# Optimization experiments

Hardware: AMD Instinct MI355X
Metric: run time of the kernel (lower is better)

The kernel has to match this reference:

```python
import jax, jax.numpy as jnp
from jax import lax
import numpy as np

D_MODEL = 1024
BATCH = 4
SEQ = 4096
DEPTH = 2

GRID_W = 64
CTX_LEN = 256
HEAD_DIM = 64
ROPE_BASE = 10000.0
EPS = 1e-6
NEG = -1e30
A_Q_HEADS = D_MODEL // (2 * HEAD_DIM)
A_KV_HEADS = 2
WINDOW = 128
BLOCK = 128
B_DV = 128
B_DK = 64
B_HEADS = D_MODEL // (2 * B_DV)
GATE_RANK = 16
GATE_TAU = 16.0
GLA_CHUNK = 64
C_HEADS = D_MODEL // HEAD_DIM
NA_ROWS = 8
NA_COLS = 16
NA_QCOLS = 16
NA_KCOLS = 32
D_FF = -(-8 * D_MODEL // (3 * 256)) * 256

A_Q = A_Q_HEADS * HEAD_DIM
A_KV = A_KV_HEADS * HEAD_DIM
B_QK = B_HEADS * B_DK
B_V = B_HEADS * B_DV
AB_SIZES = (A_Q, A_KV, A_KV, B_QK, B_QK, B_V, B_V, GATE_RANK, GATE_RANK)
AB_SPLITS = [int(s) for s in np.cumsum(AB_SIZES)[:-1]]
AB_IN = int(sum(AB_SIZES))
AB_OUT = A_Q + B_V
N_EVEN = (DEPTH + 1) // 2
N_ODD = DEPTH // 2


def rms_norm(x, g):
    xf = x.astype(jnp.float32)
    y = xf * lax.rsqrt(jnp.mean(xf * xf, axis=-1, keepdims=True) + EPS)
    return (y * g.astype(jnp.float32)).astype(x.dtype)


def to_heads(t, n):
    b, s, _ = t.shape
    return t.reshape(b, s, n, -1).transpose(0, 2, 1, 3)


def from_heads(t):
    b, n, s, d = t.shape
    return t.transpose(0, 2, 1, 3).reshape(b, s, n * d)


def axial_angles(T):
    nf = HEAD_DIM // 4
    inv = ROPE_BASE ** (-jnp.arange(nf, dtype=jnp.float32) / nf)
    t = jnp.arange(T)
    row = (t // GRID_W).astype(jnp.float32)
    col = (t % GRID_W).astype(jnp.float32)
    return row[:, None] * inv[None, :], col[:, None] * inv[None, :]


def rope_2d(t, ang_r, ang_c):
    half = t.shape[-1] // 2
    def rot(u, ang):
        u1, u2 = jnp.split(u, 2, axis=-1)
        cos = jnp.cos(ang).astype(u.dtype)
        sin = jnp.sin(ang).astype(u.dtype)
        return jnp.concatenate([u1 * cos - u2 * sin, u2 * cos + u1 * sin], axis=-1)
    return jnp.concatenate([rot(t[..., :half], ang_r), rot(t[..., half:], ang_c)], axis=-1)


def window_attention(q, k, v, qc, kc, vc, sink, need_ctx):
    b, hq, T, dh = q.shape
    hkv = k.shape[1]
    g = hq // hkv
    nb = T // BLOCK
    scale = dh ** -0.5
    qb = q.reshape(b, hkv, g, nb, BLOCK, dh)

    def band(t):
        tp = jnp.pad(t, ((0, 0), (0, 0), (BLOCK, BLOCK), (0, 0))).reshape(b, hkv, nb + 2, BLOCK, dh)
        return jnp.concatenate([tp[:, :, :-2], tp[:, :, 1:-1], tp[:, :, 2:]], axis=3)

    kb, vb = band(k), band(v)
    s_loc = jnp.einsum('bhgnqd,bhnkd->bhgnqk', qb, kb).astype(jnp.float32) * scale
    qpos = jnp.arange(nb)[:, None] * BLOCK + jnp.arange(BLOCK)[None, :]
    kpos = (jnp.arange(nb)[:, None] - 1) * BLOCK + jnp.arange(3 * BLOCK)[None, :]
    valid = ((jnp.abs(qpos[:, :, None] - kpos[:, None, :]) <= WINDOW)
             & (kpos >= 0)[:, None, :] & (kpos < T)[:, None, :])
    s_loc = jnp.where(valid, s_loc, NEG)
    s_ctx = jnp.einsum('bhgnqd,bhld->bhgnql', qb, kc).astype(jnp.float32) * scale
    sink_f = sink.astype(jnp.float32).reshape(1, hkv, g, 1, 1, 1)
    sink_l = jnp.broadcast_to(sink_f, s_loc.shape[:-1] + (1,))
    p = jax.nn.softmax(jnp.concatenate([s_loc, s_ctx, sink_l], axis=-1), axis=-1)
    nk = 3 * BLOCK
    L = kc.shape[2]
    o = (jnp.einsum('bhgnqk,bhnkd->bhgnqd', p[..., :nk].astype(v.dtype), vb)
         + jnp.einsum('bhgnql,bhld->bhgnqd', p[..., nk:nk + L].astype(v.dtype), vc))
    o = o.reshape(b, hq, T, dh)
    oc = None
    if need_ctx:
        qcb = qc.reshape(b, hkv, g, L, dh)
        sc = jnp.einsum('bhgqd,bhkd->bhgqk', qcb, kc).astype(jnp.float32) * scale
        sink_c = jnp.broadcast_to(sink.astype(jnp.float32).reshape(1, hkv, g, 1, 1), sc.shape[:-1] + (1,))
        pc = jax.nn.softmax(jnp.concatenate([sc, sink_c], axis=-1), axis=-1)
        oc = jnp.einsum('bhgqk,bhkd->bhgqd', pc[..., :L].astype(vc.dtype), vc).reshape(b, hq, L, dh)
    return o, oc


def gla_chunked(q, k, v, log_a, s0):
    b, h, T, dk = q.shape
    dv = v.shape[-1]
    n = T // GLA_CHUNK
    r = lambda t: t.reshape(b, h, n, GLA_CHUNK, t.shape[-1])
    q, k, v, la = r(q), r(k), r(v), r(log_a)
    cum = jnp.cumsum(la, axis=3)
    cum_last = cum[:, :, :, -1:, :]
    qg = q * jnp.exp(cum)
    kg = k * jnp.exp(-cum)
    kd = k * jnp.exp(cum_last - cum)
    causal = jnp.tril(jnp.ones((GLA_CHUNK, GLA_CHUNK), dtype=bool))
    att = jnp.where(causal, jnp.einsum('bhncd,bhnsd->bhncs', qg, kg), 0.0)
    o = jnp.einsum('bhncs,bhnsv->bhncv', att, v)
    ds = jnp.einsum('bhncd,bhncv->bhndv', kd, v)
    decay = jnp.exp(cum_last[:, :, :, 0, :])

    def step(s, inp):
        dcy, d = inp
        return dcy[..., None] * s + d, s

    s_fin, s_in = lax.scan(step, s0, (jnp.moveaxis(decay, 2, 0), jnp.moveaxis(ds, 2, 0)))
    s_in = jnp.moveaxis(s_in, 0, 2)
    o = o + jnp.einsum('bhncd,bhndv->bhncv', qg, s_in)
    return o.reshape(b, h, T, dv), s_fin


def gla_final_state(k, v, log_a):
    cum = jnp.cumsum(log_a, axis=2)
    kd = k * jnp.exp(cum[:, :, -1:, :] - cum)
    return jnp.einsum('bhtd,bhtv->bhdv', kd, v)


def bidir_gla(q, k, v, lf, lb, qc, kc, vc, lfc, lbc, need_ctx):
    flip = lambda t: t[:, :, ::-1]
    b, h, _, dk = q.shape
    dv = v.shape[-1]
    oc = None
    if need_ctx:
        zero = jnp.zeros((b, h, dk, dv), jnp.float32)
        oc_f, sc_f = gla_chunked(qc, kc, vc, lfc, zero)
        oc_b, sc_b = gla_chunked(flip(qc), flip(kc), flip(vc), flip(lbc), zero)
        oc = oc_f + flip(oc_b)
    else:
        sc_f = gla_final_state(kc, vc, lfc)
        sc_b = gla_final_state(flip(kc), flip(vc), flip(lbc))
    o_f, _ = gla_chunked(q, k, v, lf, sc_f)
    o_b, _ = gla_chunked(flip(q), flip(k), flip(v), flip(lb), sc_b)
    return o_f + flip(o_b), oc


def parallel_window_gla(hl, hc, w_in, w_out, sink, gf_w, gf_b, gb_w, gb_b, norm_g, ang_r, ang_c, need_ctx):
    def project(h):
        aq, ak, av, bq, bk, bv, bo, rf, rb = jnp.split(h @ w_in, AB_SPLITS, axis=-1)
        log_f = jax.nn.log_sigmoid((rf @ gf_w + gf_b).astype(jnp.float32)) / GATE_TAU
        log_b = jax.nn.log_sigmoid((rb @ gb_w + gb_b).astype(jnp.float32)) / GATE_TAU
        a = (to_heads(aq, A_Q_HEADS), to_heads(ak, A_KV_HEADS), to_heads(av, A_KV_HEADS))
        g = (to_heads(bq, B_HEADS).astype(jnp.float32) * B_DK ** -0.5,
             to_heads(bk, B_HEADS).astype(jnp.float32),
             to_heads(bv, B_HEADS).astype(jnp.float32),
             to_heads(log_f, B_HEADS), to_heads(log_b, B_HEADS))
        return a, g, bo

    (aq, ak, av), (bq, bk, bv, lf, lb), bo = project(hl)
    (aqc, akc, avc), (bqc, bkc, bvc, lfc, lbc), boc = project(hc)
    aq = rope_2d(aq, ang_r, ang_c)
    ak = rope_2d(ak, ang_r, ang_c)
    oa, oac = window_attention(aq, ak, av, aqc, akc, avc, sink, need_ctx)
    ob, obc = bidir_gla(bq, bk, bv, lf, lb, bqc, bkc, bvc, lfc, lbc, need_ctx)

    def gla_out(o, og):
        o = o * lax.rsqrt(jnp.mean(o * o, axis=-1, keepdims=True) + EPS)
        o = o * norm_g.astype(jnp.float32).reshape(B_HEADS, 1, B_DV)
        return from_heads(o).astype(og.dtype) * jax.nn.silu(og)

    yl = jnp.concatenate([from_heads(oa), gla_out(ob, bo)], axis=-1) @ w_out
    yc = None
    if need_ctx:
        yc = jnp.concatenate([from_heads(oac), gla_out(obc, boc)], axis=-1) @ w_out
    return yl, yc


def neighbourhood_attention(q, k, v, kc, vc, rel_bias):
    b, h, T, dh = q.shape
    rows = T // GRID_W
    kh = min(NA_ROWS, rows)
    scale = dh ** -0.5
    n_seg = GRID_W // NA_QCOLS
    kg = k.reshape(b, h, rows, GRID_W, dh)
    vg = v.reshape(b, h, rows, GRID_W, dh)
    qcol = np.arange(GRID_W).reshape(n_seg, NA_QCOLS)
    cs = np.clip(qcol - NA_COLS // 2, 0, GRID_W - NA_COLS)
    seg_start = np.clip(np.arange(n_seg) * NA_QCOLS - NA_COLS // 2, 0, GRID_W - NA_KCOLS)
    keycol = seg_start[:, None] + np.arange(NA_KCOLS)[None, :]
    col_ok = (keycol[:, None, :] >= cs[:, :, None]) & (keycol[:, None, :] < cs[:, :, None] + NA_COLS)
    col_off = np.clip(keycol[:, None, :] - qcol[:, :, None] + NA_COLS - 1, 0, 2 * NA_COLS - 2)
    bias_cols = rel_bias.astype(jnp.float32)[:, :, col_off]
    col_ok = jnp.asarray(col_ok)[:, :, None, :]

    def row_block(args):
        r, q_row = args
        rs = jnp.clip(r - kh // 2, 0, rows - kh)
        k_seg = lax.dynamic_slice_in_dim(kg, rs, kh, axis=2)[:, :, :, keycol]
        v_seg = lax.dynamic_slice_in_dim(vg, rs, kh, axis=2)[:, :, :, keycol]
        q_seg = q_row.reshape(b, h, n_seg, NA_QCOLS, dh)
        s = jnp.einsum('bhjqd,bhrjkd->bhjqrk', q_seg, k_seg).astype(jnp.float32) * scale
        row_off = rs + jnp.arange(kh) - r + NA_ROWS - 1
        bias = bias_cols[:, row_off].transpose(0, 2, 3, 1, 4)
        s = jnp.where(col_ok, s + bias[None], NEG)
        s_loc = s.reshape(b, h, n_seg, NA_QCOLS, kh * NA_KCOLS)
        s_ctx = jnp.einsum('bhjqd,bhld->bhjql', q_seg, kc).astype(jnp.float32) * scale
        p = jax.nn.softmax(jnp.concatenate([s_loc, s_ctx], axis=-1), axis=-1)
        nloc = kh * NA_KCOLS
        p_loc = p[..., :nloc].reshape(b, h, n_seg, NA_QCOLS, kh, NA_KCOLS).astype(v.dtype)
        o = (jnp.einsum('bhjqrk,bhrjkd->bhjqd', p_loc, v_seg)
             + jnp.einsum('bhjql,bhld->bhjqd', p[..., nloc:].astype(vc.dtype), vc))
        return o.reshape(b, h, GRID_W, dh)

    q_rows = jnp.moveaxis(q.reshape(b, h, rows, GRID_W, dh), 2, 0)
    out = lax.map(row_block, (jnp.arange(rows), q_rows))
    return jnp.moveaxis(out, 0, 2).reshape(b, h, T, dh)


def neighbourhood_mixer(hl, hc, w_in, w_out, rel_bias, need_ctx):
    q, k, v = [to_heads(t, C_HEADS) for t in jnp.split(hl @ w_in, 3, axis=-1)]
    qc, kc, vc = [to_heads(t, C_HEADS) for t in jnp.split(hc @ w_in, 3, axis=-1)]
    yl = from_heads(neighbourhood_attention(q, k, v, kc, vc, rel_bias)) @ w_out
    yc = None
    if need_ctx:
        sc = jnp.einsum('bhqd,bhkd->bhqk', qc, kc).astype(jnp.float32) * HEAD_DIM ** -0.5
        pc = jax.nn.softmax(sc, axis=-1).astype(vc.dtype)
        yc = from_heads(jnp.einsum('bhqk,bhkd->bhqd', pc, vc)) @ w_out
    return yl, yc
# ... rest of the reference not shown
```

## Files before the change

kernel.hip:

```cpp
#include <hip/hip_runtime.h>
#include <hip/hip_cooperative_groups.h>
#include <cstdio>
#include <cstdint>
namespace cg = cooperative_groups;
namespace pg8 {
#define PG8_LAS __attribute__((address_space(3)))
typedef unsigned short bf16_t;
typedef short bf16x8 __attribute__((ext_vector_type(8)));
typedef float f32x4 __attribute__((ext_vector_type(4)));
typedef unsigned u32x4 __attribute__((ext_vector_type(4)));
constexpr int BM = 256, BK = 64, HALF = 128, HTB = HALF * BK * 2  , STAGE_BYTES = 8 * HTB, NXCD = 8, WGM = 8;

__host__ __device__ __forceinline__ int lds_byte(int r, int c) { const int st = (r >> 4) * 2 + (c >> 5), rr = r & 15, cc = c & 31, ob = rr * 64 + cc * 2; return st * 1024 + (ob ^ (((ob >> 9) & 1) << 5)); }
__host__ __device__ __forceinline__ void stage_rc(int b, int& R, int& C) { const int st = b / 1024, sb = b % 1024, swz = sb ^ (((sb >> 9) & 1) << 5); R = (st >> 1) * 16 + swz / 64; C = (st & 1) * 32 + (swz % 64) / 2; }
__host__ __device__ __forceinline__ int perm32(int rho) { const int n = rho >> 4, i = rho & 15; return 8 * (i >> 2) + 4 * n + (i & 3); }

struct Unit { int pm, pn; };
struct Gemm { const bf16_t* A; const bf16_t* Bt; int M, N, K, Kext; };

struct StaticOrder {
    int nM, nN, nwg, G, c;
    __host__ __device__ void init(int M, int N, int G_, int c_) { nM = M / BM; nN = N / BM; nwg = nM * nN; G = G_; c = c_; }
    __host__ __device__ bool next(int i, Unit& u) const {
        const long L = (long)i * G + c; if (L >= nwg) return false;
// ... 368 lines not shown
        const float rstd = __builtin_amdgcn_rsqf(wave_sum(s) * (1.0f / D) + EPS);
#pragma unroll
        for (int j = 0; j < 4; ++j) { const f32x4 gp = *((const f32x4*)gpost + lane + 64 * j), gt = *((const f32x4*)gate + lane + 64 * j);
            v[j] = v[j] + gt * (yv[j] * rstd * gp); }
    }
    if (xdst) {
#pragma unroll
        for (int j = 0; j < 4; ++j) *((f32x4*)xdst + lane + 64 * j) = v[j];
    }
    if (hdst) {
        float s = 0.f;
#pragma unroll
        for (int j = 0; j < 4; ++j) s += (v[j].x * v[j].x + v[j].y * v[j].y) + (v[j].z * v[j].z + v[j].w * v[j].w);
        const float rstd = __builtin_amdgcn_rsqf(wave_sum(s) * (1.0f / D) + EPS);
#pragma unroll
        for (int j = 0; j < 4; ++j) { const f32x4 gp = *((const f32x4*)gpre + lane + 64 * j), sh = *((const f32x4*)shift + lane + 64 * j), sc = *((const f32x4*)scale + lane + 64 * j);
            const f32x4 h = v[j] * rstd * gp * (sc + 1.0f) + sh;
            u32x2 w; w.x = pk2(h.x, h.y); w.y = pk2(h.z, h.w);
            *((u32x2*)hdst + lane + 64 * j) = w; }
    }
}
DI void phase_rows(const Args& a, int mode, int layer, int lane, int wave) {
    unsigned char* ws = a.ws;
    const float* MOD = (const float*)(ws + WS_MOD);
    bf16* H = (bf16*)(ws + WS_HO); const bf16* YF = (const bf16*)(ws + WS_YF); const bf16* PART = (const bf16*)(ws + WS_PART); float* XC = (float*)(ws + WS_XC);
    const int gw = blockIdx.x * NWAVES + wave, NGW = gridDim.x * NWAVES;
    const int nrows = (layer == 0) ? MT : NLAT;
    for (int m = gw; m < nrows; m += NGW) {
        const bool lat = m < NLAT; const int s = lat ? (m >> 12) : 4;
        const float* mod = MOD + (size_t)(layer * 5 + s) * 6144;
        float* xcur = lat ? a.out + (size_t)m * D : XC + (size_t)(m - NLAT) * D;
        if (mode == 0) {
            const float* xin = lat ? a.in[I_X] + (size_t)m * D : a.in[I_CTX] + (size_t)(m - NLAT) * D;
            row_op(xin, nullptr, 0, nullptr, nullptr, nullptr, a.in[I_GMPRE], mod, mod + 1024, H + (size_t)m * D, lane);
        } else if (mode == 1) {
            const float* xin = (layer == 0) ? (lat ? a.in[I_X] + (size_t)m * D : a.in[I_CTX] + (size_t)(m - NLAT) * D) : xcur;
            row_op(xin, (layer == 0 && !lat) ? PART + (size_t)(m - NLAT) * D : YF + (size_t)m * D, (layer == 0 && !lat) ? 4 : 1, a.in[I_GMPOST] + layer * D, mod + 2048, xcur, a.in[I_GFPRE] + layer * D, mod + 3072, mod + 4096, H + (size_t)m * D, lane);
        } else {
            if (layer == 0) { const float* mod1 = MOD + (size_t)(5 + s) * 6144;
                row_op(xcur, lat ? YF + (size_t)m * D : PART + (size_t)(m - NLAT) * D, lat ? 1 : 11, a.in[I_GFPOST], mod + 5120, xcur, a.in[I_GMPRE] + D, mod1, mod1 + 1024, H + (size_t)m * D, lane); }
            else row_op(xcur, YF + (size_t)m * D, 1, a.in[I_GFPOST] + D, mod + 5120, xcur, nullptr, nullptr, nullptr, nullptr, lane);
        }
    }
}

DI float xmax_quads(float x) {
    unsigned u = __float_as_uint(x);
    auto r = __builtin_amdgcn_permlane16_swap(u, u, false, false);
    u = __float_as_uint(fmaxf(__uint_as_float(r[0]), __uint_as_float(r[1])));
    auto r2 = __builtin_amdgcn_permlane32_swap(u, u, false, false);
    return fmaxf(__uint_as_float(r2[0]), __uint_as_float(r2[1]));
}
DI float xsum_quads(float x) {
    unsigned u = __float_as_uint(x);
    auto r = __builtin_amdgcn_permlane16_swap(u, u, false, false);
    u = __float_as_uint(__uint_as_float(r[0]) + __uint_as_float(r[1]));
    auto r2 = __builtin_amdgcn_permlane32_swap(u, u, false, false);
    return __uint_as_float(r2[0]) + __uint_as_float(r2[1]);
}
struct KVFrag { bf16x8 kf[2][2]; bf16x8 vf[4]; };
DI void kv_load(KVFrag& f, const bf16* kp, int kld, const bf16* vp, int vld, int fr, int fq) {
#pragma unroll
    for (int h = 0; h < 2; ++h)
#pragma unroll
        for (int ks = 0; ks < 2; ++ks) f.kf[h][ks] = *(const bf16x8*)(kp + (size_t)((fr >> 2) * 8 + h * 4 + (fr & 3)) * kld + ks * 32 + fq * 8);
#pragma unroll
    for (int nt = 0; nt < 4; ++nt) f.vf[nt] = *(const bf16x8*)(vp + (size_t)(nt * 16 + fr) * vld + fq * 8);
}
template <int MODE>
DI void attn_one(f32x4 (&o)[4], float& mrun, float& lrun, const bf16x8 (&qf)[2], const KVFrag& f, float sc2, int d0, unsigned okmask, const float (&bias)[8]) {
    f32x4 s0 = {0.f, 0.f, 0.f, 0.f}, s1 = {0.f, 0.f, 0.f, 0.f};
    s0 = MFMA16(f.kf[0][0], qf[0], s0); s0 = MFMA16(f.kf[0][1], qf[1], s0);
    s1 = MFMA16(f.kf[1][0], qf[0], s1); s1 = MFMA16(f.kf[1][1], qf[1], s1);
    float sv[8] = {s0[0], s0[1], s0[2], s0[3], s1[0], s1[1], s1[2], s1[3]};
    float mx = -1e30f;
#pragma unroll
    for (int i = 0; i < 8; ++i) {
        float t = sv[i] * sc2;
        if (MODE == 1) { const int dd = d0 - i; t = (dd >= -128 && dd <= 128) ? t : -1e30f; }
        if (MODE == 2) { t = ((okmask >> i) & 1u) ? t + bias[i] : -1e30f; }
        sv[i] = t; mx = fmaxf(mx, t);
    }
    mx = xmax_quads(mx);
    if (__builtin_amdgcn_ballot_w64(mx > mrun) != 0ull) {
        const float mn = fmaxf(mrun, mx), alpha = fast_exp2(mrun - mn);
        lrun *= alpha; mrun = mn;
#pragma unroll
        for (int nt = 0; nt < 4; ++nt) o[nt] = o[nt] * alpha;
    }
    float p[8], ps = 0.f;
#pragma unroll
    for (int i = 0; i < 8; ++i) { p[i] = fast_exp2(sv[i] - mrun); ps += p[i]; }
    lrun += xsum_quads(ps);
    const bf16x8 pf = pack8(p);
#pragma unroll
    for (int nt = 0; nt < 4; ++nt) o[nt] = MFMA16(f.vf[nt], pf, o[nt]);
}
DI void attn_store1(const f32x4 (&o)[4], float lrun, bf16* op, int fq) {
    const float inv = 1.0f / lrun;
#pragma unroll
    for (int nt = 0; nt < 4; ++nt) { u32x2 w; w.x = pk2(o[nt][0] * inv, o[nt][1] * inv); w.y = pk2(o[nt][2] * inv, o[nt][3] * inv);
        *(u32x2*)(op + nt * 16 + fq * 4) = w; }
}

DI void window_attn_tile(const Args& a, int wt, int lane) {
    const bf16* P = (const bf16*)(a.ws + WS_P); const bf16* VtA = (const bf16*)(a.ws + WS_YF); bf16* O = (bf16*)(a.ws + WS_HO);
    const int fr = lane & 15, fq = lane >> 4;
    const bool isctx = wt >= 2048;
    int b, kvh, q0; size_t qrow;
    if (!isctx) { b = wt >> 9; kvh = (wt >> 8) & 1; q0 = (wt & 255) * 16; qrow = (size_t)b * SEQ + q0 + fr; }
    else { const int ct = wt - 2048; b = ct >> 5; kvh = (ct >> 4) & 1; q0 = (ct & 15) * 16; qrow = (size_t)NLAT + b * CTXL + q0 + fr; }
    bf16x8 qf[4][2]; f32x4 o[4][4]; float mrun[4], lrun[4];
#pragma unroll
    for (int g = 0; g < 4; ++g) {
#pragma unroll
        for (int ks = 0; ks < 2; ++ks) qf[g][ks] = *(const bf16x8*)(P + qrow * LDP0 + C_AQ + (kvh * 4 + g) * 64 + ks * 32 + fq * 8);
#pragma unroll
        for (int nt = 0; nt < 4; ++nt) o[g][nt] = (f32x4){0.f, 0.f, 0.f, 0.f};
        mrun[g] = a.in[I_SINK][kvh * 4 + g] * LOG2E; lrun[g] = 1.0f;
    }
    const float sc2 = 0.125f * LOG2E;
    const float nob[8] = {0.f, 0.f, 0.f, 0.f, 0.f, 0.f, 0.f, 0.f};
    const bf16* vbase = VtA + (size_t)((b * 2 + kvh) * 64) * KEYS;
    const bf16* kctx = P + (size_t)(NLAT + b * CTXL) * LDP0 + C_AK + kvh * 64;
    const bf16* kloc = P + (size_t)(b * SEQ) * LDP0 + C_AK + kvh * 64;
    const int tlo = (q0 - 128 > 0 ? q0 - 128 : 0) & ~31, thi = (q0 + 16 + 128 < SEQ) ? q0 + 16 + 128 : SEQ;
    const int ntile = isctx ? 8 : 8 + (thi - tlo + 31) / 32;
#define WIN_LOAD(F, t) do { const int t_ = (t); const int k0_ = t_ < 8 ? t_ * 32 : tlo + (t_ - 8) * 32; \
        kv_load(F, (t_ < 8 ? kctx : kloc) + (size_t)k0_ * LDP0, LDP0, vbase + (t_ < 8 ? SEQ : 0) + k0_, KEYS, fr, fq); } while (0)
#define WIN_PROC(F, t) do { const int t_ = (t); const int d0_ = t_ < 8 ? 0 : q0 + fr - (tlo + (t_ - 8) * 32) - fq * 8; \
        _Pragma("unroll") for (int g = 0; g < 4; ++g) attn_one<1>(o[g], mrun[g], lrun[g], qf[g], F, sc2, d0_, 0u, nob); } while (0)
    KVFrag A, B;
    WIN_LOAD(A, 0);
    for (int t = 0; t < ntile; t += 2) {
        WIN_LOAD(B, (t + 1 < ntile ? t + 1 : ntile - 1));
        WIN_PROC(A, t);
        WIN_LOAD(A, (t + 2 < ntile ? t + 2 : ntile - 1));
        if (t + 1 < ntile) WIN_PROC(B, t + 1);
    }
#undef WIN_LOAD
#undef WIN_PROC
#pragma unroll
    for (int g = 0; g < 4; ++g) attn_store1(o[g], lrun[g], O + qrow * D + (kvh * 4 + g) * 64, fq);
}

template <int NR>
DI void na_attn_group(const Args& a, int gid, int lane, LAS float* btab  ) {
    const bf16* P = (const bf16*)(a.ws + WS_P); const bf16* VtC = (const bf16*)(a.ws + WS_YF); bf16* O = (bf16*)(a.ws + WS_HO);
    const int fr = lane & 15, fq = lane >> 4;
    constexpr int NRG = 64 / NR; const int j = gid & 3, r0 = ((gid >> 2) % NRG) * NR, h = ((gid >> 2) / NRG) & 15, b = (gid >> 2) / (NRG * 16);
    { const float* relb = a.in[I_RELB] + h * 465;
      for (int i = lane; i < 465; i += 64) btab[i] = relb[i] * LOG2E;
      asm volatile("s_waitcnt vmcnt(0) lgkmcnt(0)" ::: "memory"); }
    bf16x8 qf[NR][2]; f32x4 o[NR][4]; float mrun[NR], lrun[NR];
#pragma unroll
    for (int qi = 0; qi < NR; ++qi) { const size_t qrow = (size_t)b * SEQ + (r0 + qi) * 64 + j * 16 + fr;
#pragma unroll
        for (int ks = 0; ks < 2; ++ks) qf[qi][ks] = *(const bf16x8*)(P + qrow * LDP1 + h * 64 + ks * 32 + fq * 8);
#pragma unroll
        for (int nt = 0; nt < 4; ++nt) o[qi][nt] = (f32x4){0.f, 0.f, 0.f, 0.f};
        mrun[qi] = -1e30f; lrun[qi] = 0.f; }
    const float sc2 = 0.125f * LOG2E;
    const float nob[8] = {0.f, 0.f, 0.f, 0.f, 0.f, 0.f, 0.f, 0.f};
    const bf16* vbase = VtC + (size_t)((b * 16 + h) * 64) * KEYS;
    const bf16* kctx = P + (size_t)(NLAT + b * CTXL) * LDP1 + 1024 + h * 64;
    const bf16* kloc = P + (size_t)(b * SEQ) * LDP1 + 1024 + h * 64;
    const int seg_start = j == 0 ? 0 : (j == 1 ? 8 : (j == 2 ? 24 : 32));
    const int qcol = j * 16 + fr; const int cs = qcol - 8 < 0 ? 0 : (qcol - 8 > 48 ? 48 : qcol - 8);
    unsigned okmask = 0u; int coloff[8];
#pragma unroll
    for (int i = 0; i < 8; ++i) { const int keycol = seg_start + fq * 8 + i; if (keycol >= cs && keycol < cs + 16) okmask |= 1u << i;
        int co = keycol - qcol + 15; co = co < 0 ? 0 : (co > 30 ? 30 : co); coloff[i] = co; }
    const int rsa = r0 - 4 < 0 ? 0 : (r0 - 4 > 56 ? 56 : r0 - 4);
    const int rsb = r0 + NR - 1 - 4 < 0 ? 0 : (r0 + NR - 1 - 4 > 56 ? 56 : r0 + NR - 1 - 4);
    const int nloc = rsb + 8 - rsa, ntile = 8 + nloc;
#define NA_LOAD(F, t) do { const int t_ = (t); const int k0_ = t_ < 8 ? t_ * 32 : (rsa + t_ - 8) * 64 + seg_start; \
        kv_load(F, (t_ < 8 ? kctx : kloc) + (size_t)k0_ * LDP1, LDP1, vbase + (t_ < 8 ? SEQ : 0) + k0_, KEYS, fr, fq); } while (0)
#define NA_PROC(F, t) do { const int t_ = (t); \
        if (t_ < 8) { _Pragma("unroll") for (int qi = 0; qi < NR; ++qi) attn_one<0>(o[qi], mrun[qi], lrun[qi], qf[qi], F, sc2, 0, 0u, nob); } \
        else { const int R_ = rsa + t_ - 8; \
            _Pragma("unroll") for (int qi = 0; qi < NR; ++qi) { const int r_ = r0 + qi; const int rs_ = r_ - 4 < 0 ? 0 : (r_ - 4 > 56 ? 56 : r_ - 4); \
                if (R_ >= rs_ && R_ < rs_ + 8) { const LAS float* rb_ = btab + (R_ - r_ + 7) * 31; float bias_[8]; \
                    _Pragma("unroll") for (int e = 0; e < 8; ++e) bias_[e] = rb_[coloff[e]]; \
                    attn_one<2>(o[qi], mrun[qi], lrun[qi], qf[qi], F, sc2, 0, okmask, bias_); } } } } while (0)
    KVFrag A, B;
    NA_LOAD(A, 0);
    for (int t = 0; t < ntile; t += 2) {
        NA_LOAD(B, (t + 1 < ntile ? t + 1 : ntile - 1));
        NA_PROC(A, t);
        NA_LOAD(A, (t + 2 < ntile ? t + 2 : ntile - 1));
        if (t + 1 < ntile) NA_PROC(B, t + 1);
    }
#undef NA_LOAD
#undef NA_PROC
#pragma unroll
    for (int qi = 0; qi < NR; ++qi) attn_store1(o[qi], lrun[qi], O + ((size_t)b * SEQ + (r0 + qi) * 64 + j * 16 + fr) * D + h * 64, fq);
}

DI void vt_unit(const bf16* P, int ldp, int vcol, int nh, bf16* Vt, int unit, LAS unsigned char* scr, int lane) {
    const int kb = unit % 68, bh = unit / 68, h = bh % nh, b = bh / nh;
    const size_t row0 = kb < 64 ? (size_t)b * SEQ + kb * 64 : (size_t)NLAT + b * CTXL + (kb - 64) * 64;
    LAS unsigned short* t = (LAS unsigned short*)scr;
#pragma unroll
    for (int i = 0; i < 8; ++i) { const int key = (lane >> 3) + 8 * i, ch = lane & 7;
        const u32x4 v = *(const u32x4*)(P + (row0 + key) * ldp + vcol + h * 64 + ch * 8);
        *(LAS u32x4*)(t + key * 72 + ch * 8) = v; }
    asm volatile("s_waitcnt lgkmcnt(0)" ::: "memory");
    bf16* dst = Vt + (size_t)(bh * 64 + lane) * KEYS + kb * 64;
#pragma unroll
    for (int g8 = 0; g8 < 8; ++g8) { unsigned short e[8];
#pragma unroll
        for (int i = 0; i < 8; ++i) e[i] = t[(g8 * 8 + i) * 72 + lane];
        u32x4 w; w.x = e[0] | ((unsigned)e[1] << 16); w.y = e[2] | ((unsigned)e[3] << 16); w.z = e[4] | ((unsigned)e[5] << 16); w.w = e[6] | ((unsigned)e[7] << 16);
        *(u32x4*)(dst + g8 * 8) = w; }
    asm volatile("s_waitcnt lgkmcnt(0)" ::: "memory");
}

constexpr int L_GW = 0, L_CUM = 4608, L_A = 21248, L_B = 30464, L_ATT = 39680, L_VT = 48896, L_SSQ = 67328, L_TOT = 67840;
DI size_t chunk_row0(int b, int n) { return n < 64 ? (size_t)b * SEQ + n * 64 : (size_t)NLAT + b * CTXL + (n - 64) * 64; }
DI float* st_ptr(const Args& a, int seq, int n) { return n < 64 ? a.out + (size_t)(seq * 64 + n) * 8192 : (float*)(a.ws + WS_STC) + (size_t)(seq * 4 + (n - 64)) * 8192; }

DI void gla_cum(const Args& a, LAS unsigned char* lds, const bf16* P, size_t row0, int h, int dir, int tid) {
    LAS float* rfl = (LAS float*)(lds + L_GW); LAS float* tot = (LAS float*)(lds + L_TOT); LAS float* cum = (LAS float*)(lds + L_CUM);
    const float* gw = a.in[dir ? I_GBW : I_GFW]; const float* gb = a.in[dir ? I_GBB : I_GFB];
    const int lane = tid & 63, w = tid >> 6;
    { const int c = tid >> 3, r2 = (tid & 7) * 2; const unsigned v = *(const unsigned*)(P + (row0 + c) * LDP0 + (dir ? C_RB : C_RF) + r2);
      rfl[c * 16 + r2] = __uint_as_float(v << 16); rfl[c * 16 + r2 + 1] = __uint_as_float(v & 0xffff0000u); }
    float gwr[16];
#pragma unroll
    for (int r = 0; r < 16; ++r) gwr[r] = gw[r * 256 + h * 64 + lane];
    const float gbv = gb[h * 64 + lane];
    __syncthreads();
    float la[8];
#pragma unroll
    for (int i = 0; i < 8; ++i) { const int c = w * 8 + i; float x = gbv;
#pragma unroll
        for (int r = 0; r < 16; ++r) x += rfl[c * 16 + r] * gwr[r];
        la[i] = (fminf(x, 0.f) - __logf(1.0f + __expf(-fabsf(x)))) * (1.0f / 16.0f); }
    if (dir == 0) {
#pragma unroll
        for (int i = 1; i < 8; ++i) la[i] += la[i - 1];
        tot[w * 64 + lane] = la[7];
    } else {
#pragma unroll
        for (int i = 6; i >= 0; --i) la[i] += la[i + 1];
        tot[w * 64 + lane] = la[0];
    }
    __syncthreads();
    float off = 0.f;
#pragma unroll
    for (int w2 = 0; w2 < 8; ++w2) { const float t = tot[w2 * 64 + lane]; off += ((dir == 0) ? (w2 < w) : (w2 > w)) ? t : 0.f; }
#pragma unroll
    for (int i = 0; i < 8; ++i) cum[(w * 8 + i) * 65 + lane] = la[i] + off;
    __syncthreads();
}
DI void gla_load_vt(LAS unsigned char* lds, const bf16* P, size_t row0, int h, int tid) {
    LAS unsigned short* vT = (LAS unsigned short*)(lds + L_VT);
    const int c = tid >> 3, dg = tid & 7;
    const bf16* vp = P + (row0 + c) * LDP0 + C_BV + h * 128 + dg * 16;
    const bf16x8 v0 = *(const bf16x8*)vp, v1 = *(const bf16x8*)(vp + 8);
#pragma unroll
    for (int e = 0; e < 8; ++e) { vT[(dg * 16 + e) * 72 + c] = (unsigned short)v0[e]; vT[(dg * 16 + 8 + e) * 72 + c] = (unsigned short)v1[e]; }
}
DI void gla_g1_unit(const Args& a, LAS unsigned char* lds, int unit, int tid, int lane, int wave) {
    const bf16* P = (const bf16*)(a.ws + WS_P);
    const int n = unit % NCHUNK, seq = unit / NCHUNK, dir = seq & 1, h = (seq >> 1) & 3, b = seq >> 3;
    const size_t row0 = chunk_row0(b, n);
    const bf16x8 kraw = *(const bf16x8*)(P + (row0 + (tid >> 3)) * LDP0 + C_BK + h * 64 + (tid & 7) * 8);
    gla_load_vt(lds, P, row0, h, tid);
    gla_cum(a, lds, P, row0, h, dir, tid);
    LAS float* cum = (LAS float*)(lds + L_CUM); LAS unsigned short* kdT = (LAS unsigned short*)(lds + L_A); LAS unsigned short* vT = (LAS unsigned short*)(lds + L_VT);
    const int cend = dir ? 0 : 63;
    { const int c = tid >> 3, dg = tid & 7; float kk[8]; unpack8(kraw, kk);
#pragma unroll
      for (int dd = 0; dd < 8; ++dd) { const int d = dg * 8 + dd; const float v = kk[dd] * __expf(cum[cend * 65 + d] - cum[c * 65 + d]); kdT[d * 72 + c] = (unsigned short)(pk2(v, 0.f) & 0xffffu); } }
    if (tid < 64) ((float*)(a.ws + WS_DEC))[(size_t)(seq * NCHUNK + n) * 64 + tid] = __expf(cum[cend * 65 + tid]);
    __syncthreads();
    const int fr = lane & 15, fq = lane >> 4;
    bf16x8 av[2];
// ... 90 lines not shown
        const f32x4 g4 = *(const f32x4*)(a.in[I_GNORM] + h * 128 + dv0);
        const u32x2 bw = *(const u32x2*)(P + row * LDP0 + C_BO + h * 128 + dv0);
        const float g0 = __uint_as_float(bw.x << 16), g1 = __uint_as_float(bw.x & 0xffff0000u), g2 = __uint_as_float(bw.y << 16), g3 = __uint_as_float(bw.y & 0xffff0000u);
        u32x2 w; w.x = pk2(acc[nt][0] * rstd * g4[0] * silu_f(g0), acc[nt][1] * rstd * g4[1] * silu_f(g1));
        w.y = pk2(acc[nt][2] * rstd * g4[2] * silu_f(g2), acc[nt][3] * rstd * g4[3] * silu_f(g3));
        *(u32x2*)(O + row * D + 512 + h * 128 + dv0) = w; }
    __syncthreads();
}

DI void rope_row(bf16* prow, int t, int lane) {
    const int prow_pos = t >> 6, pcol_pos = t & 63;
#pragma unroll
    for (int i = 0; i < 5; ++i) { const int pi = lane + 64 * i, head = pi >> 5, rem = pi & 31, half = rem >> 4, j = rem & 15;
        const int c1 = head * 64 + half * 32 + j, pos = half ? pcol_pos : prow_pos;
        const float cs = ROPE_COS[pos * 16 + j], sn = ROPE_SIN[pos * 16 + j];
        const float u1 = bf2f(prow[c1]), u2 = bf2f(prow[c1 + 16]);
        prow[c1] = (unsigned short)(pk2(u1 * cs - u2 * sn, 0.f) & 0xffffu); prow[c1 + 16] = (unsigned short)(pk2(u2 * cs + u1 * sn, 0.f) & 0xffffu); }
}

constexpr int NPHASE = 19;
#ifndef NA_NR
#define NA_NR 2
#endif
#ifndef PROBE_MASK
#define PROBE_MASK 0u
#endif
#define REPS(k) (((PROBE_MASK >> (k)) & 1u) ? 2 : 1)
__global__ void __launch_bounds__(NTHR, 2) fwd_kernel(Args a) {
    extern __shared__ __attribute__((aligned(16))) unsigned char lds_raw[];
    LAS unsigned char* lds = (LAS unsigned char*)lds_raw;
    const int tid = threadIdx.x, lane = tid & 63, wave = __builtin_amdgcn_readfirstlane(tid >> 6);
    const int G = gridDim.x, gw = blockIdx.x * NWAVES + wave, NGW = G * NWAVES;
    unsigned char* ws = a.ws;
    const int lo = a.ph_lo, hi = a.ph_hi;
#define IN(k) (lo <= (k) && (k) < hi)
#ifndef PROBE_SYNC
#define PROBE_SYNC 1
#endif
    volatile LAS unsigned* MISC = (volatile LAS unsigned*)(lds + 131072 + 320);
    if (tid < 32) MISC[tid] = 0u;
    __syncthreads();
    unsigned* barw = (unsigned*)(ws + WS_CTL);
    XcdBarrier xbar; xbar.bar = barw; xbar.x = 0; xbar.st = MISC + 8;
    if (hi - lo > 1) {
        if (blockIdx.x == 0) { for (int i = tid; i < XCD_BAR_WORDS; i += NTHR) barw[i] = 0u; }
        cg::this_grid().sync();
        xbar = xcd_barrier_post(barw, MISC + 8);
    }
#define SEAM(k) do { if (IN(k) && IN((k) + 1)) { for (int sr_ = 0; sr_ < PROBE_SYNC; ++sr_) xcd_barrier(xbar); } } while (0)
    bf16* H = (bf16*)(ws + WS_HO); bf16* YF = (bf16*)(ws + WS_YF); bf16* P = (bf16*)(ws + WS_P);

    if (IN(0)) { for (int rep = 0; rep < REPS(0); ++rep) { phase_prologue(a, lds, tid, lane, wave); __syncthreads(); } } SEAM(0);
    if (IN(1)) { for (int rep = 0; rep < REPS(1); ++rep) phase_rows(a, 0, 0, lane, wave); } SEAM(1);
    if (IN(2)) { pg8::Gemm g{H, (const bf16*)(ws + WS_WABI), MT, LDP0, D, D}; pg8::StaticOrder S; S.init(MT, LDP0, G, (int)blockIdx.x);
        EpiStore E{P, LDP0}; pg8::gemm_phase<EpiStore, pg8::StaticOrder, true, true>(lds, g, S, E); if (REPS(2) > 1) { pg8::gemm_phase<EpiStore, pg8::StaticOrder, true, true>(lds, g, S, E); } } SEAM(2);
    if (IN(3)) {
        for (int rep = 0; rep < REPS(3); ++rep) for (int u = blockIdx.x; u < 32 * NCHUNK; u += G) gla_g1_unit(a, lds, u, tid, lane, wave);
        __syncthreads();
        for (int m = gw; m < NLAT; m += NGW) rope_row(P + (size_t)m * LDP0, m & 4095, lane);
        for (int u = gw; u < NBATCH * 2 * 68; u += NGW) vt_unit(P, LDP0, C_AV, 2, YF, u, lds + wave * 16384, lane);
    } SEAM(3);
    if (IN(4)) {
        for (int rep = 0; rep < REPS(4); ++rep) for (int wt = gw; wt < 2176; wt += NGW) window_attn_tile(a, wt, lane);
        gla_scan(a, tid);
    } SEAM(4);
    if (IN(5)) { for (int rep = 0; rep < REPS(5); ++rep) for (int u = blockIdx.x; u < 16 * NCHUNK; u += G) gla_g3_unit(a, lds, u, tid, lane, wave); } SEAM(5);
    if (IN(6)) { pg8::Gemm g{H, (const bf16*)(ws + WS_WABO), NLAT, D, D, D}; pg8::StaticOrder S; S.init(NLAT, D, G, (int)blockIdx.x);
        EpiStore E{YF, D}; pg8::gemm_phase<EpiStore, pg8::StaticOrder, true, true>(lds, g, S, E); if (REPS(6) > 1) { pg8::gemm_phase<EpiStore, pg8::StaticOrder, true, true>(lds, g, S, E); }
        { const int bx = (int)blockIdx.x, kc = bx >> 4, uu = bx & 15; OneUnit S1{uu >> 2, uu & 3, bx < 64};
          pg8::Gemm g1{H + (size_t)NLAT * D + kc * 256, (const bf16*)(ws + WS_WABO) + kc * 256, NCTX, D, D, 256};
          EpiStore E1{(bf16*)(ws + WS_PART) + (size_t)kc * NCTX * D, D}; pg8::gemm_phase<EpiStore, OneUnit, true, true>(lds, g1, S1, E1); } } SEAM(6);
    if (IN(7)) { for (int rep = 0; rep < REPS(7); ++rep) phase_rows(a, 1, 0, lane, wave); } SEAM(7);
    if (IN(8)) { pg8::Gemm g{H, (const bf16*)(ws + WS_WFI), MT, 2 * FF, D, D}; pg8::StaticOrder S; S.init(MT, 2 * FF, G, (int)blockIdx.x);
        EpiSwiglu E{P, FF}; pg8::gemm_phase<EpiSwiglu, pg8::StaticOrder, true, true>(lds, g, S, E); if (REPS(8) > 1) { pg8::gemm_phase<EpiSwiglu, pg8::StaticOrder, true, true>(lds, g, S, E); } } SEAM(8);
    if (IN(9)) { pg8::Gemm g{P, (const bf16*)(ws + WS_WFO), NLAT, D, FF, FF}; pg8::StaticOrder S; S.init(NLAT, D, G, (int)blockIdx.x);
        EpiStore E{YF, D}; pg8::gemm_phase<EpiStore, pg8::StaticOrder, true, true>(lds, g, S, E); if (REPS(9) > 1) { pg8::gemm_phase<EpiStore, pg8::StaticOrder, true, true>(lds, g, S, E); }
        { const int bx = (int)blockIdx.x, kc = bx >> 4, uu = bx & 15; OneUnit S1{uu >> 2, uu & 3, bx < 176};
          pg8::Gemm g1{P + (size_t)NLAT * FF + kc * 256, (const bf16*)(ws + WS_WFO) + kc * 256, NCTX, D, FF, 256};
          EpiStore E1{(bf16*)(ws + WS_PART) + (size_t)kc * NCTX * D, D}; pg8::gemm_phase<EpiStore, OneUnit, true, true>(lds, g1, S1, E1); } } SEAM(9);
    if (IN(10)) { phase_rows(a, 2, 0, lane, wave); } SEAM(10);
    if (IN(11)) { pg8::Gemm g{H, (const bf16*)(ws + WS_WNI), MT, LDP1, D, D}; pg8::StaticOrder S; S.init(MT, LDP1, G, (int)blockIdx.x);
        EpiStore E{P, LDP1}; pg8::gemm_phase<EpiStore, pg8::StaticOrder, true, true>(lds, g, S, E); if (REPS(11) > 1) { pg8::gemm_phase<EpiStore, pg8::StaticOrder, true, true>(lds, g, S, E); } } SEAM(11);
    if (IN(12)) { for (int rep = 0; rep < REPS(12); ++rep) for (int u = gw; u < NBATCH * 16 * 68; u += NGW) vt_unit(P, LDP1, 2048, 16, YF, u, lds + wave * 16384, lane); } SEAM(12);
    if (IN(13)) { for (int rep = 0; rep < REPS(13); ++rep) for (int gid = gw; gid < 16384 / NA_NR; gid += NGW) na_attn_group<NA_NR>(a, gid, lane, (LAS float*)(lds + wave * 16384)); } SEAM(13);
    if (IN(14)) { pg8::Gemm g{H, (const bf16*)(ws + WS_WNO), NLAT, D, D, D}; pg8::StaticOrder S; S.init(NLAT, D, G, (int)blockIdx.x);
        EpiStore E{YF, D}; pg8::gemm_phase<EpiStore, pg8::StaticOrder, true, true>(lds, g, S, E); if (REPS(14) > 1) { pg8::gemm_phase<EpiStore, pg8::StaticOrder, true, true>(lds, g, S, E); } } SEAM(14);
    if (IN(15)) { phase_rows(a, 1, 1, lane, wave); } SEAM(15);
    if (IN(16)) { pg8::Gemm g{H, (const bf16*)(ws + WS_WFI) + (size_t)5632 * 1024, NLAT, 2 * FF, D, D}; pg8::StaticOrder S; S.init(NLAT, 2 * FF, G, (int)blockIdx.x);
        EpiSwiglu E{P, FF}; pg8::gemm_phase<EpiSwiglu, pg8::StaticOrder, true, true>(lds, g, S, E); if (REPS(16) > 1) { pg8::gemm_phase<EpiSwiglu, pg8::StaticOrder, true, true>(lds, g, S, E); } } SEAM(16);
    if (IN(17)) { pg8::Gemm g{P, (const bf16*)(ws + WS_WFO) + (size_t)1024 * FF, NLAT, D, FF, FF}; pg8::StaticOrder S; S.init(NLAT, D, G, (int)blockIdx.x);
        EpiStore E{YF, D}; pg8::gemm_phase<EpiStore, pg8::StaticOrder, true, true>(lds, g, S, E); if (REPS(17) > 1) { pg8::gemm_phase<EpiStore, pg8::StaticOrder, true, true>(lds, g, S, E); } } SEAM(17);
    if (IN(18)) { phase_rows(a, 2, 1, lane, wave); }
#undef IN
#undef SEAM
}

extern "C" void kernel_launch(void* const* d_in, const int* in_sizes, int n_in, void* d_out, int out_size, void* d_ws, size_t ws_size, hipStream_t stream) {
    static int grid = 0;
    if (grid == 0) {
        if (n_in != 23 || out_size != NLAT * D || ws_size < WS_END) { fprintf(stderr, "kernel_launch: unexpected problem shape (n_in %d, out %d, ws %zu)\n", n_in, out_size, ws_size); grid = -1; return; }
        int dev = 0, cus = 0, per_cu = 0;
        (void)hipGetDevice(&dev); (void)hipDeviceGetAttribute(&cus, hipDeviceAttributeMultiprocessorCount, dev);
        if (hipFuncSetAttribute((const void*)fwd_kernel, hipFuncAttributeMaxDynamicSharedMemorySize, LDS_BYTES) != hipSuccess) { fprintf(stderr, "kernel_launch: hipFuncSetAttribute failed\n"); grid = -1; return; }
        (void)hipOccupancyMaxActiveBlocksPerMultiprocessor(&per_cu, (const void*)fwd_kernel, NTHR, LDS_BYTES);
        if (per_cu < 1) per_cu = 1;
        (void)hipGetLastError();
        grid = cus * per_cu;
    }
    if (grid < 0) return;
    Args a{};
    for (int i = 0; i < 23; ++i) a.in[i] = (const float*)d_in[i];
    a.out = (float*)d_out; a.ws = (unsigned char*)d_ws;
#if COOP
    a.ph_lo = 0; a.ph_hi = NPHASE;
    void* args[] = {&a};
    hipError_t e = hipLaunchCooperativeKernel((const void*)fwd_kernel, dim3(grid), dim3(NTHR), args, LDS_BYTES, stream);
    if (e != hipSuccess) fprintf(stderr, "cooperative launch failed: %s (grid %d)\n", hipGetErrorString(e), grid);
#else
    for (int p = 0; p < NPHASE; ++p) { a.ph_lo = p; a.ph_hi = p + 1; hipLaunchKernelGGL(fwd_kernel, dim3(grid), dim3(NTHR), LDS_BYTES, stream, a); }
#endif
}
```

Measured before the change: 1.480 ms.

## Stage neighbourhood-attention K/V tiles in shared LDS per workgroup

Replaces the per-wave neighbourhood attention groups with a workgroup-level unit that loads the context K/V and bias table into LDS once and streams local key rows through a double-buffered LDS tile shared by all waves. The aim is to cut redundant global K/V reads, since each wave previously fetched its own fragments. The online-softmax rescale is now always executed instead of being gated by a ballot, which removes a branch but adds exp work. Per-row __syncthreads couple the waves and can add stall time, and the larger LDS footprint may reduce occupancy.

```diff
diff --git a/kernel.hip b/kernel.hip
--- a/kernel.hip
+++ b/kernel.hip
@@ -474,7 +474,7 @@
         sv[i] = t; mx = fmaxf(mx, t);
     }
     mx = xmax_quads(mx);
-    if (__builtin_amdgcn_ballot_w64(mx > mrun) != 0ull) {
+    {
         const float mn = fmaxf(mrun, mx), alpha = fast_exp2(mrun - mn);
         lrun *= alpha; mrun = mn;
 #pragma unroll
@@ -575,18 +575,97 @@
                 if (R_ >= rs_ && R_ < rs_ + 8) { const LAS float* rb_ = btab + (R_ - r_ + 7) * 31; float bias_[8]; \
                     _Pragma("unroll") for (int e = 0; e < 8; ++e) bias_[e] = rb_[coloff[e]]; \
                     attn_one<2>(o[qi], mrun[qi], lrun[qi], qf[qi], F, sc2, 0, okmask, bias_); } } } } while (0)
-    KVFrag A, B;
-    NA_LOAD(A, 0);
-    for (int t = 0; t < ntile; t += 2) {
-        NA_LOAD(B, (t + 1 < ntile ? t + 1 : ntile - 1));
-        NA_PROC(A, t);
-        NA_LOAD(A, (t + 2 < ntile ? t + 2 : ntile - 1));
-        if (t + 1 < ntile) NA_PROC(B, t + 1);
+    if (NR <= 2) {
+        KVFrag A, B;
+        NA_LOAD(A, 0);
+        for (int t = 0; t < ntile; t += 2) {
+            NA_LOAD(B, (t + 1 < ntile ? t + 1 : ntile - 1));
+            NA_PROC(A, t);
+            NA_LOAD(A, (t + 2 < ntile ? t + 2 : ntile - 1));
+            if (t + 1 < ntile) NA_PROC(B, t + 1);
+        }
+    } else {
+        KVFrag A;
+        for (int t = 0; t < ntile; ++t) { NA_LOAD(A, t); NA_PROC(A, t); }
     }
 #undef NA_LOAD
 #undef NA_PROC
 #pragma unroll
     for (int qi = 0; qi < NR; ++qi) attn_store1(o[qi], lrun[qi], O + ((size_t)b * SEQ + (r0 + qi) * 64 + j * 16 + fr) * D + h * 64, fq);
+}
+
+constexpr int NA_KC = 0, NA_VC = 36864, NA_KR = 70656, NA_VR = 89088, NA_BT = 107520;
+DI void kv_load_lds(KVFrag& f, const LAS unsigned short* kimg, const LAS unsigned short* vimg, int vpitch, int fr, int fq) {
+#pragma unroll
+    for (int h = 0; h < 2; ++h)
+#pragma unroll
+        for (int ks = 0; ks < 2; ++ks) f.kf[h][ks] = *(const LAS bf16x8*)(kimg + ((fr >> 2) * 8 + h * 4 + (fr & 3)) * 72 + ks * 32 + fq * 8);
+#pragma unroll
+    for (int nt = 0; nt < 4; ++nt) f.vf[nt] = *(const LAS bf16x8*)(vimg + (nt * 16 + fr) * vpitch + fq * 8);
+}
+DI void na_attn_unit(const Args& a, LAS unsigned char* lds, int unit, int tid, int lane, int wave) {
+    const bf16* P = (const bf16*)(a.ws + WS_P); const bf16* VtC = (const bf16*)(a.ws + WS_YF); bf16* O = (bf16*)(a.ws + WS_HO);
+    LAS unsigned short* KC = (LAS unsigned short*)(lds + NA_KC); LAS unsigned short* VC = (LAS unsigned short*)(lds + NA_VC);
+    LAS unsigned short* KR = (LAS unsigned short*)(lds + NA_KR); LAS unsigned short* VR = (LAS unsigned short*)(lds + NA_VR); LAS float* bt = (LAS float*)(lds + NA_BT);
+    const int fr = lane & 15, fq = lane >> 4;
+    const int r0 = (unit & 15) * 4, h = (unit >> 4) & 15, b = unit >> 8;
+    const int qr = r0 + (wave >> 1), jb = (wave & 1) * 2;
+    const bf16* vglob = VtC + (size_t)((b * 16 + h) * 64) * KEYS;
+    const bf16* kglob = P + (size_t)(b * SEQ) * LDP1 + 1024 + h * 64;
+    const int rsa = r0 - 4 < 0 ? 0 : (r0 - 4 > 56 ? 56 : r0 - 4);
+    const int rsb = r0 + 3 - 4 < 0 ? 0 : (r0 + 3 - 4 > 56 ? 56 : r0 + 3 - 4);
+    const int nloc = rsb + 8 - rsa;
+    for (int i = tid; i < 465; i += NTHR) bt[i] = a.in[I_RELB][h * 465 + i] * LOG2E;
+    { const int row = tid >> 1, half = tid & 1; const bf16* src = P + (size_t)(NLAT + b * CTXL + row) * LDP1 + 1024 + h * 64 + half * 32;
+#pragma unroll
+      for (int i = 0; i < 4; ++i) *(LAS u32x4*)(KC + row * 72 + half * 32 + i * 8) = *(const u32x4*)(src + i * 8); }
+    { const int d = tid >> 3, ch = tid & 7; const bf16* src = vglob + (size_t)d * KEYS + SEQ + ch * 32;
+#pragma unroll
+      for (int i = 0; i < 4; ++i) *(LAS u32x4*)(VC + d * 264 + ch * 32 + i * 8) = *(const u32x4*)(src + i * 8); }
+    const int srow = tid >> 3, sch = (tid & 7) * 8;
+    { const u32x4 kreg = *(const u32x4*)(kglob + (size_t)(rsa * 64 + srow) * LDP1 + sch), vreg = *(const u32x4*)(vglob + (size_t)srow * KEYS + rsa * 64 + sch);
+      *(LAS u32x4*)(KR + srow * 72 + sch) = kreg; *(LAS u32x4*)(VR + srow * 72 + sch) = vreg; }
+    bf16x8 qf[2][2]; f32x4 o[2][4]; float mrun[2], lrun[2];
+#pragma unroll
+    for (int qi = 0; qi < 2; ++qi) { const size_t qrow = (size_t)b * SEQ + qr * 64 + (jb + qi) * 16 + fr;
+#pragma unroll
+        for (int ks = 0; ks < 2; ++ks) qf[qi][ks] = *(const bf16x8*)(P + qrow * LDP1 + h * 64 + ks * 32 + fq * 8);
+#pragma unroll
+        for (int nt = 0; nt < 4; ++nt) o[qi][nt] = (f32x4){0.f, 0.f, 0.f, 0.f};
+        mrun[qi] = -1e30f; lrun[qi] = 0.f; }
+    const float sc2 = 0.125f * LOG2E;
+    const float nob[8] = {0.f, 0.f, 0.f, 0.f, 0.f, 0.f, 0.f, 0.f};
+    __syncthreads();
+    for (int t8 = 0; t8 < 8; ++t8) { KVFrag F; kv_load_lds(F, KC + t8 * 32 * 72, VC + t8 * 32, 264, fr, fq);
+#pragma unroll
+        for (int qi = 0; qi < 2; ++qi) attn_one<0>(o[qi], mrun[qi], lrun[qi], qf[qi], F, sc2, 0, 0u, nob); }
+    int seg_start[2], cbase[2]; unsigned okmask[2];
+#pragma unroll
+    for (int qi = 0; qi < 2; ++qi) { const int j = jb + qi; seg_start[qi] = j == 0 ? 0 : (j == 1 ? 8 : (j == 2 ? 24 : 32));
+        const int qcol = j * 16 + fr; const int cs = qcol - 8 < 0 ? 0 : (qcol - 8 > 48 ? 48 : qcol - 8);
+        unsigned m = 0u;
+#pragma unroll
+        for (int i = 0; i < 8; ++i) { const int keycol = seg_start[qi] + fq * 8 + i; if (keycol >= cs && keycol < cs + 16) m |= 1u << i; }
+        okmask[qi] = m; cbase[qi] = seg_start[qi] + fq * 8 - qcol + 15; }
+    const int rsq = qr - 4 < 0 ? 0 : (qr - 4 > 56 ? 56 : qr - 4);
+    for (int t = 0; t < nloc; ++t) {
+        const int R = rsa + t, cur = t & 1;
+        u32x4 kreg = {0u, 0u, 0u, 0u}, vreg = {0u, 0u, 0u, 0u};
+        if (t + 1 < nloc) { kreg = *(const u32x4*)(kglob + (size_t)((R + 1) * 64 + srow) * LDP1 + sch); vreg = *(const u32x4*)(vglob + (size_t)srow * KEYS + (R + 1) * 64 + sch); }
+        if (R >= rsq && R < rsq + 8) {
+            const LAS float* rb = bt + (R - qr + 7) * 31;
+#pragma unroll
+            for (int qi = 0; qi < 2; ++qi) { KVFrag F; kv_load_lds(F, KR + cur * 4608 + seg_start[qi] * 72, VR + cur * 4608 + seg_start[qi], 72, fr, fq);
+                float bias[8];
+#pragma unroll
+                for (int e = 0; e < 8; ++e) { int co = cbase[qi] + e; co = co < 0 ? 0 : (co > 30 ? 30 : co); bias[e] = rb[co]; }
+                attn_one<2>(o[qi], mrun[qi], lrun[qi], qf[qi], F, sc2, 0, okmask[qi], bias); }
+        }
+        if (t + 1 < nloc) { *(LAS u32x4*)(KR + (cur ^ 1) * 4608 + srow * 72 + sch) = kreg; *(LAS u32x4*)(VR + (cur ^ 1) * 4608 + srow * 72 + sch) = vreg; }
+        __syncthreads();
+    }
+#pragma unroll
+    for (int qi = 0; qi < 2; ++qi) attn_store1(o[qi], lrun[qi], O + ((size_t)b * SEQ + qr * 64 + (jb + qi) * 16 + fr) * D + h * 64, fq);
 }
 
 DI void vt_unit(const bf16* P, int ldp, int vcol, int nh, bf16* Vt, int unit, LAS unsigned char* scr, int lane) {
@@ -843,7 +922,7 @@
     if (IN(11)) { pg8::Gemm g{H, (const bf16*)(ws + WS_WNI), MT, LDP1, D, D}; pg8::StaticOrder S; S.init(MT, LDP1, G, (int)blockIdx.x);
         EpiStore E{P, LDP1}; pg8::gemm_phase<EpiStore, pg8::StaticOrder, true, true>(lds, g, S, E); if (REPS(11) > 1) { pg8::gemm_phase<EpiStore, pg8::StaticOrder, true, true>(lds, g, S, E); } } SEAM(11);
     if (IN(12)) { for (int rep = 0; rep < REPS(12); ++rep) for (int u = gw; u < NBATCH * 16 * 68; u += NGW) vt_unit(P, LDP1, 2048, 16, YF, u, lds + wave * 16384, lane); } SEAM(12);
-    if (IN(13)) { for (int rep = 0; rep < REPS(13); ++rep) for (int gid = gw; gid < 16384 / NA_NR; gid += NGW) na_attn_group<NA_NR>(a, gid, lane, (LAS float*)(lds + wave * 16384)); } SEAM(13);
+    if (IN(13)) { for (int rep = 0; rep < REPS(13); ++rep) for (int u = blockIdx.x; u < 1024; u += G) na_attn_unit(a, lds, u, tid, lane, wave); } SEAM(13);
     if (IN(14)) { pg8::Gemm g{H, (const bf16*)(ws + WS_WNO), NLAT, D, D, D}; pg8::StaticOrder S; S.init(NLAT, D, G, (int)blockIdx.x);
         EpiStore E{YF, D}; pg8::gemm_phase<EpiStore, pg8::StaticOrder, true, true>(lds, g, S, E); if (REPS(14) > 1) { pg8::gemm_phase<EpiStore, pg8::StaticOrder, true, true>(lds, g, S, E); } } SEAM(14);
     if (IN(15)) { phase_rows(a, 1, 1, lane, wave); } SEAM(15);
```

Measured after the change: 1.417 ms. -4.3%, faster.
